# Performance work log

Hardware: AMD Instinct MI355X
Metric: run time of the kernel (lower is better)

Reference implementation:

```python
import math
import jax, jax.numpy as jnp
from jax import lax

D_MODEL = 1024
BATCH = 4
SEQ = 4096
DEPTH = 1
DEC_BATCH = 8
DEC_SEQ = 16
PAST_LEN = 4096

CHUNK = 64
Q_BLOCK = 128
ROPE_THETA = 10000.0
EPS = 1e-6
NEG = -1e30
MACARON = 0.5
D_FF = 2816
ATT_HEADS = 4
ATT_DH = 64
ATT_QK_W = ATT_HEADS * 2 * ATT_DH
ATT_V_W = ATT_HEADS * 2 * ATT_DH
RW_HEAD = 64
RW_W = D_MODEL // 2
RW_HEADS = RW_W // RW_HEAD
W_LORA = 64
A_LORA = 64
G_LORA = 128
SHIFT_W = 3 * RW_W + W_LORA + A_LORA + G_LORA
LNX_EPS = 64e-5
GATE_W = 2 * D_MODEL
IN_W = 2 * ATT_QK_W + ATT_V_W + SHIFT_W + GATE_W


def rms_norm(x, g, eps=EPS):
    xf = x.astype(jnp.float32)
    y = xf * lax.rsqrt(jnp.mean(xf * xf, axis=-1, keepdims=True) + eps)
    return (y * g.astype(jnp.float32)).astype(x.dtype)


def swiglu(x, w_in, w_out):
    gate, up = jnp.split(x @ w_in, 2, axis=-1)
    return (jax.nn.silu(gate) * up) @ w_out


def sandwich_ffn(x, pre_g, w_in, w_out, post_g):
    return x + MACARON * rms_norm(swiglu(rms_norm(x, pre_g), w_in, w_out), post_g)


def rope(x, pos):
    half = ATT_DH // 2
    inv = ROPE_THETA ** (-jnp.arange(half, dtype=jnp.float32) / half)
    ang = pos.astype(jnp.float32)[:, None] * inv[None, :]
    cos = jnp.cos(ang)[None, :, None, None, :]
    sin = jnp.sin(ang)[None, :, None, None, :]
    xf = x.astype(jnp.float32)
    x1, x2 = xf[..., :half], xf[..., half:]
    return jnp.concatenate([x1 * cos - x2 * sin, x1 * sin + x2 * cos], axis=-1).astype(x.dtype)


def diff_core(q, k, v, lam, mask):
    s = jnp.einsum('bqhmd,bkhmd->bhmqk', q, k).astype(jnp.float32) * (ATT_DH ** -0.5)
    if mask is not None:
        s = jnp.where(mask, s, NEG)
    pr = jax.nn.softmax(s, axis=-1)
    a = pr[:, :, 0] - lam * pr[:, :, 1]
    return jnp.einsum('bhqk,bkhe->bqhe', a, v.astype(jnp.float32))


def diff_attention(z_q, z_k, z_v, pos, lam, lam_init, subln_g, cache_k, cache_v):
    B, T, _ = z_q.shape
    q = rope(z_q.reshape(B, T, ATT_HEADS, 2, ATT_DH), pos)
    k = rope(z_k.reshape(B, T, ATT_HEADS, 2, ATT_DH), pos)
    v = z_v.reshape(B, T, ATT_HEADS, 2 * ATT_DH)
    if cache_k is None:
        nb = T // Q_BLOCK
        qb = jnp.moveaxis(q.reshape(B, nb, Q_BLOCK, ATT_HEADS, 2, ATT_DH), 1, 0)
        key_chunk = jnp.arange(T) // CHUNK

        def block(args):
            qi, bi = args
            q_chunk = (bi * Q_BLOCK + jnp.arange(Q_BLOCK)) // CHUNK
            mask = key_chunk[None, :] <= q_chunk[:, None]
            return diff_core(qi, k, v, lam, mask)

        o = lax.map(block, (qb, jnp.arange(nb)))
        o = jnp.moveaxis(o, 0, 1).reshape(B, T, ATT_HEADS, 2 * ATT_DH)
    else:
        keys = jnp.concatenate([cache_k.astype(k.dtype), k], axis=1)
        vals = jnp.concatenate([cache_v.astype(v.dtype), v], axis=1)
        o = diff_core(q, keys, vals, lam, None)
    o = o * lax.rsqrt(jnp.mean(o * o, axis=-1, keepdims=True) + EPS) * subln_g.astype(jnp.float32) * (1.0 - lam_init)
    return o.reshape(B, T, ATT_V_W).astype(z_v.dtype), k, v


def wkv7_scan(r, decay, k, v, kk, a, S0):
    def step(S, inp):
        r_t, w_t, k_t, v_t, kk_t, a_t = inp
        sa = jnp.einsum('bhij,bhj->bhi', S, -kk_t)
        S = S * w_t[:, :, None, :] + sa[..., None] * (kk_t * a_t)[:, :, None, :] + v_t[..., None] * k_t[:, :, None, :]
        y = jnp.einsum('bhij,bhj->bhi', S, r_t)
        return S, y

    xs = tuple(jnp.moveaxis(t, 1, 0) for t in (r, decay, k, v, kk, a))
    S, ys = lax.scan(step, S0, xs)
    return jnp.moveaxis(ys, 0, 1), S


def rwkv7_branch(z_rw, S0, shift0, p):
    B, T, _ = z_rw.shape
    prev = jnp.concatenate([shift0.astype(z_rw.dtype), z_rw[:, :-1]], axis=1)
    zs = (z_rw + (prev - z_rw) * p['rwkv_mu']).astype(jnp.float32)
    r, k, v, zw, za, zg = jnp.split(zs, [RW_W, 2 * RW_W, 3 * RW_W, 3 * RW_W + W_LORA, 3 * RW_W + W_LORA + A_LORA], axis=-1)
    w = -jax.nn.softplus(-(p['rwkv_w0'].astype(jnp.float32) + jnp.tanh(zw) @ p['rwkv_w2'].astype(jnp.float32))) - 0.5
    decay = jnp.exp(-jnp.exp(w))
    a = jax.nn.sigmoid(p['rwkv_a0'].astype(jnp.float32) + za @ p['rwkv_a2'].astype(jnp.float32))
    g = jax.nn.sigmoid(zg) @ p['rwkv_g2'].astype(jnp.float32)
    heads = lambda t: t.reshape(B, T, RW_HEADS, RW_HEAD)
    kk = heads(k * p['rwkv_k_k'].astype(jnp.float32))
    kk = kk / jnp.maximum(jnp.sqrt(jnp.sum(kk * kk, axis=-1, keepdims=True)), 1e-12)
    k = k * (1.0 + (a - 1.0) * p['rwkv_k_a'].astype(jnp.float32))
    rh, kh, vh, ah, dh = heads(r), heads(k), heads(v), heads(a), heads(decay)
    y, S = wkv7_scan(rh, dh, kh, vh, kk, ah, S0.astype(jnp.float32))
    mu = jnp.mean(y, axis=-1, keepdims=True)
    var = jnp.mean(jnp.square(y - mu), axis=-1, keepdims=True)
    y = ((y - mu) * lax.rsqrt(var + LNX_EPS)).reshape(B, T, RW_W)
    y = y * p['rwkv_lnx_g'].astype(jnp.float32) + p['rwkv_lnx_b'].astype(jnp.float32)
    bonus = jnp.sum(rh * kh * p['rwkv_r_k'].astype(jnp.float32), axis=-1, keepdims=True) * vh
    out = (y + bonus.reshape(B, T, RW_W)) * g
    return out.astype(z_rw.dtype), S, z_rw[:, -1:]


def layer(x, pos, l, p, cache_k, cache_v, S0, shift0):
    h = sandwich_ffn(x, p['ffn1_pre_g'], p['ffn1_w_in'], p['ffn1_w_out'], p['ffn1_post_g'])
    u = rms_norm(h, p['mix_pre_g'])
    z = u @ p['w_in']
    o1 = ATT_QK_W
    o2 = 2 * ATT_QK_W
    o3 = o2 + ATT_V_W
    o4 = o3 + SHIFT_W
    z_q, z_k, z_v, z_rw, z_g = jnp.split(z, [o1, o2, o3, o4], axis=-1)
    lam_init = 0.8 - 0.6 * math.exp(-0.3 * l)
    f32 = lambda t: t.astype(jnp.float32)
    lam = (jnp.exp(jnp.sum(f32(p['att_lambda_q1']) * f32(p['att_lambda_k1'])))
           - jnp.exp(jnp.sum(f32(p['att_lambda_q2']) * f32(p['att_lambda_k2']))) + lam_init)
    o_att, k_rows, v_rows = diff_attention(z_q, z_k, z_v, pos, lam, lam_init, p['att_subln_g'], cache_k, cache_v)
    o_rw, S, shift = rwkv7_branch(z_rw, S0, shift0, p)
    gate_att, gate_rw = jnp.split(jax.nn.sigmoid(z_g), 2, axis=-1)
    merged = gate_att * (o_att @ p['w_o_att']) + gate_rw * (o_rw @ p['w_o_rwkv'])
    h = h + rms_norm(merged @ p['w_out'], p['mix_post_g'])
    y = sandwich_ffn(h, p['ffn2_pre_g'], p['ffn2_w_in'], p['ffn2_w_out'], p['ffn2_post_g'])
    return y, k_rows, v_rows, S, shift


def setup_inputs(seed: int = 0) -> dict:
    key = jax.random.key(seed)
    ks = iter(jax.random.split(key, 48))
    L = DEPTH

    def nrm(shape, scale):
        return scale * jax.random.normal(next(ks), shape, jnp.float32)

    def gain(n):
        return 1.0 + nrm((L, n), 0.05)

    return {
        'x_prompt': nrm((BATCH, SEQ, D_MODEL), 1.0),
        'x_sample': nrm((DEC_BATCH, DEC_SEQ, D_MODEL), 1.0),
        'cache_att_k': nrm((L, DEC_BATCH, PAST_LEN, ATT_HEADS, 2, ATT_DH), 1.0),
        'cache_att_v': nrm((L, DEC_BATCH, PAST_LEN, ATT_HEADS, 2 * ATT_DH), 1.0),
        'state_rwkv': nrm((L, DEC_BATCH, RW_HEADS, RW_HEAD, RW_HEAD), 0.3),
        'state_shift': nrm((L, DEC_BATCH, 1, SHIFT_W), 1.0),
        'ffn1_pre_g': gain(D_MODEL),
        'ffn1_w_in': nrm((L, D_MODEL, 2 * D_FF), D_MODEL ** -0.5),
        'ffn1_w_out': nrm((L, D_FF, D_MODEL), D_FF ** -0.5),
        'ffn1_post_g': gain(D_MODEL),
        'mix_pre_g': gain(D_MODEL),
        'w_in': nrm((L, D_MODEL, IN_W), D_MODEL ** -0.5),
        'att_lambda_q1': nrm((L, ATT_DH), 0.1),
        'att_lambda_k1': nrm((L, ATT_DH), 0.1),
        'att_lambda_q2': nrm((L, ATT_DH), 0.1),
        'att_lambda_k2': nrm((L, ATT_DH), 0.1),
        'att_subln_g': gain(2 * ATT_DH),
        'rwkv_mu': jax.random.uniform(next(ks), (L, SHIFT_W), jnp.float32),
        'rwkv_w0': jax.random.uniform(next(ks), (L, RW_W), jnp.float32, minval=-6.0, maxval=0.0),
        'rwkv_w2': nrm((L, W_LORA, RW_W), 0.5 * W_LORA ** -0.5),
        'rwkv_a0': nrm((L, RW_W), 0.1),
        'rwkv_a2': nrm((L, A_LORA, RW_W), 0.5 * A_LORA ** -0.5),
        'rwkv_g2': nrm((L, G_LORA, RW_W), G_LORA ** -0.5),
        'rwkv_k_k': 0.85 + nrm((L, RW_W), 0.05),
        'rwkv_k_a': 1.0 + nrm((L, RW_W), 0.05),
        'rwkv_r_k': nrm((L, RW_HEADS, RW_HEAD), 0.1),
        'rwkv_lnx_g': gain(RW_W),
        'rwkv_lnx_b': nrm((L, RW_W), 0.02),
        'w_o_att': nrm((L, ATT_V_W, D_MODEL), ATT_V_W ** -0.5),
        'w_o_rwkv': nrm((L, RW_W, D_MODEL), RW_W ** -0.5),
        'w_out': nrm((L, D_MODEL, D_MODEL), D_MODEL ** -0.5),
        'mix_post_g': gain(D_MODEL),
        'ffn2_pre_g': gain(D_MODEL),
        'ffn2_w_in': nrm((L, D_MODEL, 2 * D_FF), D_MODEL ** -0.5),
        'ffn2_w_out': nrm((L, D_FF, D_MODEL), D_FF ** -0.5),
        'ffn2_post_g': gain(D_MODEL),
    }


def reference(x_prompt, x_sample, cache_att_k, cache_att_v, state_rwkv, state_shift,
              ffn1_pre_g, ffn1_w_in, ffn1_w_out, ffn1_post_g, mix_pre_g, w_in,
              att_lambda_q1, att_lambda_k1, att_lambda_q2, att_lambda_k2, att_subln_g,
              rwkv_mu, rwkv_w0, rwkv_w2, rwkv_a0, rwkv_a2, rwkv_g2, rwkv_k_k, rwkv_k_a,
              rwkv_r_k, rwkv_lnx_g, rwkv_lnx_b, w_o_att, w_o_rwkv, w_out, mix_post_g,
              ffn2_pre_g, ffn2_w_in, ffn2_w_out, ffn2_post_g):
    Bp, Tp, _ = x_prompt.shape
    Bs, Ts, _ = x_sample.shape
    past = cache_att_k.shape[2]
    pos_p = jnp.arange(Tp)
    pos_s = past + jnp.arange(Ts)
    xp, xs = x_prompt, x_sample
    kp_l, vp_l, sp_l, shp_l = [], [], [], []
    ks_l, vs_l, ss_l, shs_l = [], [], [], []
    for l in range(DEPTH):
        p = dict(
            ffn1_pre_g=ffn1_pre_g[l], ffn1_w_in=ffn1_w_in[l], ffn1_w_out=ffn1_w_out[l], ffn1_post_g=ffn1_post_g[l],
            mix_pre_g=mix_pre_g[l], w_in=w_in[l],
            att_lambda_q1=att_lambda_q1[l], att_lambda_k1=att_lambda_k1[l],
            att_lambda_q2=att_lambda_q2[l], att_lambda_k2=att_lambda_k2[l], att_subln_g=att_subln_g[l],
            rwkv_mu=rwkv_mu[l], rwkv_w0=rwkv_w0[l], rwkv_w2=rwkv_w2[l], rwkv_a0=rwkv_a0[l], rwkv_a2=rwkv_a2[l],
            rwkv_g2=rwkv_g2[l], rwkv_k_k=rwkv_k_k[l], rwkv_k_a=rwkv_k_a[l], rwkv_r_k=rwkv_r_k[l],
            rwkv_lnx_g=rwkv_lnx_g[l], rwkv_lnx_b=rwkv_lnx_b[l],
            w_o_att=w_o_att[l], w_o_rwkv=w_o_rwkv[l], w_out=w_out[l], mix_post_g=mix_post_g[l],
            ffn2_pre_g=ffn2_pre_g[l], ffn2_w_in=ffn2_w_in[l], ffn2_w_out=ffn2_w_out[l], ffn2_post_g=ffn2_post_g[l],
# ... rest of the reference not shown
```

## Files before the change

kernel.hip:

```cpp
#include <hip/hip_runtime.h>
#include <hip/hip_cooperative_groups.h>
#include <cstdio>
#include <cstdint>
namespace cg = cooperative_groups;
namespace pg8 {
#define PG8_LAS __attribute__((address_space(3)))
typedef unsigned short bf16_t;
typedef short bf16x8 __attribute__((ext_vector_type(8)));
typedef float f32x4 __attribute__((ext_vector_type(4)));
typedef unsigned u32x4 __attribute__((ext_vector_type(4)));
constexpr int BM = 256, BK = 64, HALF = 128, HTB = HALF * BK * 2  , STAGE_BYTES = 8 * HTB, NXCD = 8, WGM = 8;

__host__ __device__ __forceinline__ int lds_byte(int r, int c) { const int st = (r >> 4) * 2 + (c >> 5), rr = r & 15, cc = c & 31, ob = rr * 64 + cc * 2; return st * 1024 + (ob ^ (((ob >> 9) & 1) << 5)); }
__host__ __device__ __forceinline__ void stage_rc(int b, int& R, int& C) { const int st = b / 1024, sb = b % 1024, swz = sb ^ (((sb >> 9) & 1) << 5); R = (st >> 1) * 16 + swz / 64; C = (st & 1) * 32 + (swz % 64) / 2; }
__host__ __device__ __forceinline__ int perm32(int rho) { const int n = rho >> 4, i = rho & 15; return 8 * (i >> 2) + 4 * n + (i & 3); }

struct Unit { int pm, pn; };
struct Gemm { const bf16_t* A; const bf16_t* Bt; int M, N, K, ld; };

struct StaticOrder {
    int nM, nN, nwg, G, c;
    __host__ __device__ void init(int M, int N, int G_, int c_) { nM = M / BM; nN = N / BM; nwg = nM * nN; G = G_; c = c_; }
    __host__ __device__ bool next(int i, Unit& u) const {
        const long L = (long)i * G + c; if (L >= nwg) return false;
// ... 675 lines not shown
    *(LAS u32x4*)(L + kso) = k0; *(LAS u32x4*)(L + kso + 32 * KS_STRIDE) = k1; *(LAS u32x2*)(L + vso) = (u32x2){v0.x, v0.y}; *(LAS u32x2*)(L + vso2) = (u32x2){v0.z, v0.w}; *(LAS u32x2*)(L + vso + 64 * VS_STRIDE) = (u32x2){v1.x, v1.y}; *(LAS u32x2*)(L + vso2 + 64 * VS_STRIDE) = (u32x2){v1.z, v1.w};
    __syncthreads();
    for (int kt = 0; kt < nkb; ++kt) {
        const LAS bf16_t* Lc = L + (kt & 1) * ATT_BUF;
        LAS bf16_t* Ln = L + ((kt + 1) & 1) * ATT_BUF;
        const bool more = kt + 1 < nkb;
        if (more) { const bf16_t* kn = kg + (size_t)(kt + 1) * 64 * 512; const bf16_t* vn = vg + (kt + 1) * 64;
            k0 = *(const u32x4*)kn; k1 = *(const u32x4*)(kn + 32 * 512); v0 = *(const u32x4*)vn; v1 = *(const u32x4*)(vn + (size_t)64 * TP); }
        if (kt < nkt) {
            bf16x8 bP[2][2];
            const LAS bf16_t* kl = Lc + q * KS_STRIDE + 8 * g;
            att_qk(A, [&](int mm, int ks, int t) { return *(const LAS bf16x8*)(kl + t * 16 * KS_STRIDE + mm * 64 + ks * 32); }, bq, 64, g, bP);
            const LAS bf16_t* vl = Lc + 64 * KS_STRIDE + q * VS_STRIDE + 8 * g;
#pragma unroll
            for (int d = 0; d < 8; ++d)
#pragma unroll
                for (int k2 = 0; k2 < 2; ++k2) {
                    const bf16x8 vf = *(const LAS bf16x8*)(vl + d * 16 * VS_STRIDE + 32 * k2);
                    A.O[0][d] = MFMA16(vf, bP[0][k2], A.O[0][d]); A.O[1][d] = MFMA16(vf, bP[1][k2], A.O[1][d]);
                }
        }
        if (more) { *(LAS u32x4*)(Ln + kso) = k0; *(LAS u32x4*)(Ln + kso + 32 * KS_STRIDE) = k1; *(LAS u32x2*)(Ln + vso) = (u32x2){v0.x, v0.y}; *(LAS u32x2*)(Ln + vso2) = (u32x2){v0.z, v0.w}; *(LAS u32x2*)(Ln + vso + 64 * VS_STRIDE) = (u32x2){v1.x, v1.y}; *(LAS u32x2*)(Ln + vso2 + 64 * VS_STRIDE) = (u32x2){v1.z, v1.w}; }
        __syncthreads();
    }
    float l0 = A.l[0], l1 = A.l[1];
    l0 += __shfl_xor(l0, 16); l0 += __shfl_xor(l0, 32); l1 += __shfl_xor(l1, 16); l1 += __shfl_xor(l1, 32);
    const float lam = att_lambda(p, lane);
    att_final(A, l0, l1, lam, p.in(16), qrow, g);
}
__device__ __forceinline__ bf16x8 cvt8(const float* s) {
    const f32x4 a = *(const f32x4*)s, b = *(const f32x4*)(s + 4);
    u32x4 w; w.x = pk2(a[0], a[1]); w.y = pk2(a[2], a[3]); w.z = pk2(b[0], b[1]); w.w = pk2(b[2], b[3]);
    return __builtin_bit_cast(bf16x8, w);
}
__device__ __forceinline__ void att_sample_unit(const Ctx& p, int bs, int h, LAS unsigned char* lds) {
    const int tid = threadIdx.x, lane = tid & 63, wave = __builtin_amdgcn_readfirstlane(tid >> 6), q = lane & 15, g = lane >> 4;
    bf16_t* QB = (bf16_t*)(p.ws() + WS_QB);
    const int row = MPR + bs * 16 + q;
    bf16_t* qrow = QB + (size_t)row * 512 + h * 128;
    bf16x8 bq[2][2];
#pragma unroll
    for (int mm = 0; mm < 2; ++mm)
#pragma unroll
        for (int ks = 0; ks < 2; ++ks) bq[mm][ks] = *(const bf16x8*)(qrow + mm * 64 + ks * 32 + 8 * g);
    AttAcc A; att_init(A);
    for (int kt = wave; kt < 65; kt += 8) {
        const bool isnew = kt == 64;
        const float* kb = isnew ? p.out() + O_KS + (size_t)bs * 16 * 512 : p.in(2) + ((size_t)bs * PAST + kt * 64) * 512;
        const float* vb = isnew ? p.out() + O_VS + (size_t)bs * 16 * 512 : p.in(3) + ((size_t)bs * PAST + kt * 64) * 512;
        const int nvalid = isnew ? 16 : 64;
        bf16x8 bP[2][2];
        att_qk(A, [&](int mm, int ks, int t) { const int key = min(16 * t + q, nvalid - 1); return cvt8(kb + (key * 512 + h * 128 + mm * 64 + ks * 32 + 8 * g)); }, bq, nvalid, g, bP);
#pragma unroll
        for (int k2 = 0; k2 < 2; ++k2)
#pragma unroll
            for (int dp = 0; dp < 4; ++dp) {
                float v[2][8];
#pragma unroll
                for (int dd = 0; dd < 2; ++dd)
#pragma unroll
                    for (int e = 0; e < 8; ++e) { const int key = min(32 * k2 + (e >> 2) * 16 + 4 * g + (e & 3), nvalid - 1); v[dd][e] = vb[key * 512 + h * 128 + 16 * (2 * dp + dd) + q]; }
#pragma unroll
                for (int dd = 0; dd < 2; ++dd) { const int d = 2 * dp + dd;
                    u32x4 w; w.x = pk2(v[dd][0], v[dd][1]); w.y = pk2(v[dd][2], v[dd][3]); w.z = pk2(v[dd][4], v[dd][5]); w.w = pk2(v[dd][6], v[dd][7]);
                    const bf16x8 vf = __builtin_bit_cast(bf16x8, w);
                    A.O[0][d] = MFMA16(vf, bP[0][k2], A.O[0][d]); A.O[1][d] = MFMA16(vf, bP[1][k2], A.O[1][d]); }
                asm volatile("" ::: "memory");
            }
    }
    float l0 = A.l[0], l1 = A.l[1];
    l0 += __shfl_xor(l0, 16); l0 += __shfl_xor(l0, 32); l1 += __shfl_xor(l1, 16); l1 += __shfl_xor(l1, 32);
    LAS float* Ob = (LAS float*)lds; LAS float* ML = Ob + 8 * 2 * 8 * 4 * 64;
#pragma unroll
    for (int mm = 0; mm < 2; ++mm)
#pragma unroll
        for (int d = 0; d < 8; ++d)
#pragma unroll
            for (int r = 0; r < 4; ++r) Ob[((((wave * 2 + mm) * 8 + d) * 4 + r) << 6) + lane] = A.O[mm][d][r];
    ML[(wave * 4 + 0) * 64 + lane] = A.m[0]; ML[(wave * 4 + 1) * 64 + lane] = A.m[1]; ML[(wave * 4 + 2) * 64 + lane] = l0; ML[(wave * 4 + 3) * 64 + lane] = l1;
    __syncthreads();
    {
        float ms0 = -1e30f, ms1 = -1e30f;
#pragma unroll
        for (int w = 0; w < 8; ++w) { ms0 = fmaxf(ms0, ML[(w * 4 + 0) * 64 + lane]); ms1 = fmaxf(ms1, ML[(w * 4 + 1) * 64 + lane]); }
        float L0 = 0.f, L1 = 0.f; f32x4 o0 = (f32x4){0.f, 0.f, 0.f, 0.f}, o1 = o0;
#pragma unroll
        for (int w = 0; w < 8; ++w) {
            const float f0 = fexp2(ML[(w * 4 + 0) * 64 + lane] - ms0), f1 = fexp2(ML[(w * 4 + 1) * 64 + lane] - ms1);
            L0 += ML[(w * 4 + 2) * 64 + lane] * f0; L1 += ML[(w * 4 + 3) * 64 + lane] * f1;
#pragma unroll
            for (int r = 0; r < 4; ++r) { o0[r] += Ob[((((w * 2 + 0) * 8 + wave) * 4 + r) << 6) + lane] * f0; o1[r] += Ob[((((w * 2 + 1) * 8 + wave) * 4 + r) << 6) + lane] * f1; }
        }
        const float lam = att_lambda(p, lane);
        const f32x4 o = o0 * (1.f / L0) - o1 * (lam / L1);
        float ss = (o[0] * o[0] + o[1] * o[1]) + (o[2] * o[2] + o[3] * o[3]);
        ss += __shfl_xor(ss, 16); ss += __shfl_xor(ss, 32);
        LAS float* SS = ML + 8 * 4 * 64;
        SS[wave * 64 + lane] = ss;
        __syncthreads();
        float tot = 0.f;
#pragma unroll
        for (int w = 0; w < 8; ++w) tot += SS[w * 64 + lane];
        const float rs = 0.8f / sqrtf(tot * (1.f / 128.f) + EPS);
        const f32x4 gg = *(const f32x4*)(p.in(16) + 16 * wave + 4 * g);
        u32x2 wv; wv.x = pk2(o[0] * rs * gg[0], o[1] * rs * gg[1]); wv.y = pk2(o[2] * rs * gg[2], o[3] * rs * gg[3]);
        *(u32x2*)(qrow + 16 * wave + 4 * g) = wv;
    }
    __syncthreads();
}

template <int CTRL> __device__ __forceinline__ float dpp_add(float x) {
    return x + __builtin_bit_cast(float, __builtin_amdgcn_update_dpp(0, __builtin_bit_cast(int, x), CTRL, 0xf, 0xf, true));
}
__device__ __forceinline__ float sum16(float x) { x = dpp_add<0xB1>(x); x = dpp_add<0x4E>(x); x = dpp_add<0x141>(x); x = dpp_add<0x140>(x); return x; }
__device__ __forceinline__ float sum8(float x) { x = dpp_add<0xB1>(x); x = dpp_add<0x4E>(x); x = dpp_add<0x141>(x); return x; }
__device__ __forceinline__ void unpack4(const u32x2 w, float (&f)[4]) { f[0] = bflo(w.x); f[1] = bfhi(w.x); f[2] = bflo(w.y); f[3] = bfhi(w.y); }
__device__ __forceinline__ void zshift4(const Ctx& p, const bf16_t* ZRW, int row, int c, const float (&mu)[4], float (&o)[4]) {
    float z[4], pv[4];
    unpack4(*(const u32x2*)(ZRW + (size_t)row * SHW + c), z);
    bool first; int bsmp = 0;
    if (row < MPR) first = (row & (TP - 1)) == 0; else { first = ((row - MPR) & 15) == 0; bsmp = (row - MPR) >> 4; }
    if (!first) unpack4(*(const u32x2*)(ZRW + (size_t)(row - 1) * SHW + c), pv);
    else if (row < MPR) { pv[0] = 0.f; pv[1] = 0.f; pv[2] = 0.f; pv[3] = 0.f; }
    else { const f32x4 s0 = *(const f32x4*)(p.in(5) + (size_t)bsmp * SHW + c); pv[0] = s0[0]; pv[1] = s0[1]; pv[2] = s0[2]; pv[3] = s0[3]; }
#pragma unroll
    for (int e = 0; e < 4; ++e) o[e] = z[e] + (pv[e] - z[e]) * mu[e];
}
constexpr int SCH = 32, SBUF_F = SCH * 320 + 16 * SCH, YP_F = SCH * 16 * 8;
struct ScanOps { f32x4 w, kk, ka, kp, rr; float v; };
__device__ __forceinline__ void scan_load(ScanOps& o, const LAS float* OP, int t) {
    o.w = *(const LAS f32x4*)(OP + t * 320); o.kk = *(const LAS f32x4*)(OP + t * 320 + 64); o.ka = *(const LAS f32x4*)(OP + t * 320 + 128);
    o.kp = *(const LAS f32x4*)(OP + t * 320 + 192); o.rr = *(const LAS f32x4*)(OP + t * 320 + 256);
}
__device__ __forceinline__ void scan_step(f32x4& S, const ScanOps& o, LAS float* yp) {
    f32x2 S0 = {S[0], S[1]}, S1 = {S[2], S[3]};
    const f32x2 k0 = {o.kk[0], o.kk[1]}, k1 = {o.kk[2], o.kk[3]};
    f32x2 t = S0 * k0; t = S1 * k1 + t;
    const float sa = -sum16(t[0] + t[1]);
    const f32x2 sav = {sa, sa}, vv = {o.v, o.v};
    const f32x2 a0 = {o.ka[0], o.ka[1]}, a1 = {o.ka[2], o.ka[3]}, p0 = {o.kp[0], o.kp[1]}, p1 = {o.kp[2], o.kp[3]}, w0 = {o.w[0], o.w[1]}, w1 = {o.w[2], o.w[3]};
    f32x2 u0 = a0 * sav; u0 = p0 * vv + u0; S0 = S0 * w0 + u0;
    f32x2 u1 = a1 * sav; u1 = p1 * vv + u1; S1 = S1 * w1 + u1;
    const f32x2 r0 = {o.rr[0], o.rr[1]}, r1 = {o.rr[2], o.rr[3]};
    f32x2 y = S0 * r0; y = S1 * r1 + y;
    *yp = dpp_add<0xB1>(y[0] + y[1]);
    S = (f32x4){S0[0], S0[1], S1[0], S1[1]};
}
__device__ __forceinline__ void scan_unit(const Ctx& p, int chain, int rq, LAS unsigned char* lds) {
    const int tid = threadIdx.x, lane = tid & 63, wave = __builtin_amdgcn_readfirstlane(tid >> 6);
    const bool smp = chain >= 32;
    const int cb = smp ? (chain - 32) >> 3 : chain >> 3, h = chain & 7, T = smp ? TS : TP, row0 = smp ? MPR + cb * TS : cb * TP;
    const int nch = (T + SCH - 1) / SCH;
    const bf16_t* ZRW = (const bf16_t*)(p.ws() + WS_ZRW);
    const float* DEC = (const float*)(p.ws() + WS_DEC); const bf16_t* AB = (const bf16_t*)(p.ws() + WS_ABUF);
    bf16_t* ORW = (bf16_t*)(p.ws() + WS_ORW);
    LAS float* B0 = (LAS float*)lds; LAS float* YB = B0 + 2 * SBUF_F;
    __syncthreads();
    if (wave >= 4) {
        const int ht = tid - 256, tt = ht >> 3, cg8 = ht & 7, c0 = h * 64 + 8 * cg8;
        const bool hasv = cg8 < 2;
        const int vx = hasv ? 1024 + h * 64 + 16 * rq + 8 * cg8 : c0;
        float mur[8], muk[8], muv[8], kkc[8], kac[8];
#pragma unroll
        for (int e = 0; e < 8; ++e) { mur[e] = p.in(17)[c0 + e]; muk[e] = p.in(17)[512 + c0 + e]; kkc[e] = p.in(23)[c0 + e]; kac[e] = p.in(24)[c0 + e]; muv[e] = p.in(17)[vx + e]; }
        struct HReg { u32x4 zr, zrp, zk, zkp, ab, zv, zvp; f32x4 d0, d1; };
        auto issue = [&](HReg& R, int c) {
            const int row = row0 + c * SCH + tt, rp = row > 0 ? row - 1 : 0;
            R.zr = *(const u32x4*)(ZRW + (size_t)row * SHW + c0); R.zrp = *(const u32x4*)(ZRW + (size_t)rp * SHW + c0);
            R.zk = *(const u32x4*)(ZRW + (size_t)row * SHW + 512 + c0); R.zkp = *(const u32x4*)(ZRW + (size_t)rp * SHW + 512 + c0);
            R.ab = *(const u32x4*)(AB + (size_t)row * 512 + c0); R.d0 = *(const f32x4*)(DEC + (size_t)row * 512 + c0); R.d1 = *(const f32x4*)(DEC + (size_t)row * 512 + c0 + 4);
            R.zv = *(const u32x4*)(ZRW + (size_t)row * SHW + vx); R.zvp = *(const u32x4*)(ZRW + (size_t)rp * SHW + vx);
        };
        auto commit = [&](const HReg& R, int c) {
            float zr[8], pr[8], zk[8], pk[8], a[8], zv[8], pv[8];
            unpack8(R.zr, zr); unpack8(R.zrp, pr); unpack8(R.zk, zk); unpack8(R.zkp, pk); unpack8(R.ab, a); unpack8(R.zv, zv); unpack8(R.zvp, pv);
            if (c == 0 && tt == 0) {
#pragma unroll
                for (int e = 0; e < 8; ++e) { pr[e] = 0.f; pk[e] = 0.f; pv[e] = 0.f; }
                if (smp) { const float* s0 = p.in(5) + (size_t)cb * SHW;
#pragma unroll
                    for (int e = 0; e < 8; ++e) { pr[e] = s0[c0 + e]; pk[e] = s0[512 + c0 + e]; pv[e] = s0[vx + e]; } }
            }
            float r[8], k[8], kk[8], n2 = 0.f;
#pragma unroll
            for (int e = 0; e < 8; ++e) { r[e] = zr[e] + (pr[e] - zr[e]) * mur[e]; k[e] = zk[e] + (pk[e] - zk[e]) * muk[e]; kk[e] = k[e] * kkc[e]; n2 += kk[e] * kk[e]; }
            n2 = sum8(n2);
            const float inv = __builtin_amdgcn_rsqf(fmaxf(n2, 1e-24f));
            float ka[8], kp[8];
#pragma unroll
            for (int e = 0; e < 8; ++e) { kk[e] *= inv; ka[e] = kk[e] * a[e]; kp[e] = k[e] * (1.f + (a[e] - 1.f) * kac[e]); }
            LAS float* OP = B0 + (c & 1) * SBUF_F + tt * 320 + 8 * cg8;
            *(LAS f32x4*)(OP) = R.d0; *(LAS f32x4*)(OP + 4) = R.d1;
            *(LAS f32x4*)(OP + 64) = (f32x4){kk[0], kk[1], kk[2], kk[3]}; *(LAS f32x4*)(OP + 68) = (f32x4){kk[4], kk[5], kk[6], kk[7]};
            *(LAS f32x4*)(OP + 128) = (f32x4){ka[0], ka[1], ka[2], ka[3]}; *(LAS f32x4*)(OP + 132) = (f32x4){ka[4], ka[5], ka[6], ka[7]};
            *(LAS f32x4*)(OP + 192) = (f32x4){kp[0], kp[1], kp[2], kp[3]}; *(LAS f32x4*)(OP + 196) = (f32x4){kp[4], kp[5], kp[6], kp[7]};
            *(LAS f32x4*)(OP + 256) = (f32x4){r[0], r[1], r[2], r[3]}; *(LAS f32x4*)(OP + 260) = (f32x4){r[4], r[5], r[6], r[7]};
            if (hasv) { LAS float* VW = B0 + (c & 1) * SBUF_F + SCH * 320 + (8 * cg8) * SCH + tt;
#pragma unroll
                for (int e = 0; e < 8; ++e) VW[e * SCH] = zv[e] + (pv[e] - zv[e]) * muv[e]; }
        };
        auto yout = [&](int c) {
            const LAS float* Y = YB + (c & 1) * YP_F + (tt * 16 + 2 * cg8) * 8;
            const f32x4 y0 = *(const LAS f32x4*)Y, y1 = *(const LAS f32x4*)(Y + 4), y2 = *(const LAS f32x4*)(Y + 8), y3 = *(const LAS f32x4*)(Y + 12);
            const f32x4 ya = y0 + y1, yb = y2 + y3;
            if (c * SCH + tt < T) *(unsigned*)(ORW + (size_t)(row0 + c * SCH + tt) * 512 + h * 64 + 16 * rq + 2 * cg8) = pk2((ya[0] + ya[1]) + (ya[2] + ya[3]), (yb[0] + yb[1]) + (yb[2] + yb[3]));
        };
        HReg R0, R1;
        issue(R0, 0); if (nch > 1) issue(R1, 1);
        for (int ci = 0; ci <= nch; ci += 2) {
            if (ci < nch) { commit(R0, ci); if (ci + 2 < nch) issue(R0, ci + 2); }
            __syncthreads();
            if (ci > 0) yout(ci - 1);
            if (ci + 1 <= nch) {
                if (ci + 1 < nch) { commit(R1, ci + 1); if (ci + 3 < nch) issue(R1, ci + 3); }
                __syncthreads();
                yout(ci);
            }
        }
    } else {
        const int rl = lane >> 4, cl = lane & 15, il = 4 * wave + rl;
        f32x4 S;
        float* sg = (smp ? p.out() + O_SS : p.out() + O_SP) + ((size_t)(cb * 8 + h) * 64 + 16 * rq + il) * 64 + 4 * cl;
        if (smp) S = *(const f32x4*)(p.in(4) + ((size_t)(cb * 8 + h) * 64 + 16 * rq + il) * 64 + 4 * cl); else S = (f32x4){0.f, 0.f, 0.f, 0.f};
        for (int ci = 0; ci < nch; ++ci) {
            __syncthreads();
            const LAS float* OP = B0 + (ci & 1) * SBUF_F + 4 * cl;
            const LAS float* VP = B0 + (ci & 1) * SBUF_F + SCH * 320 + il * SCH;
            LAS float* Y = YB + (ci & 1) * YP_F + il * 8 + (cl >> 1);
            const int nt = min(SCH, T - ci * SCH);
            ScanOps oa, ob;
            scan_load(oa, OP, 0);
            f32x2 vv = *(const LAS f32x2*)VP;
#pragma unroll 1
            for (int t = 0; t < nt; t += 4) {
                const LAS float* OPt = OP + t * 320; LAS float* Yt = Y + t * 128;
                scan_load(ob, OPt, 1);
                oa.v = vv[0]; ob.v = vv[1];
                scan_step(S, oa, Yt);
                scan_load(oa, OPt, 2);
                vv = *(const LAS f32x2*)(VP + t + 2);
                scan_step(S, ob, Yt + 128);
                scan_load(ob, OPt, 3);
                oa.v = vv[0]; ob.v = vv[1];
                scan_step(S, oa, Yt + 256);
                scan_load(oa, OP, (t + 4) & (SCH - 1));
                vv = *(const LAS f32x2*)(VP + ((t + 4) & (SCH - 1)));
                scan_step(S, ob, Yt + 384);
            }
        }
        __syncthreads();
        *(f32x4*)sg = S;
    }
}
__device__ __forceinline__ void phase_lnpass(const Ctx& p) {
    const int tid = threadIdx.x, c8 = tid & 7, h = (tid >> 3) & 7, rr = tid >> 6, c = h * 64 + 8 * c8;
    const bf16_t* ZRW = (const bf16_t*)(p.ws() + WS_ZRW); const bf16_t* AB = (const bf16_t*)(p.ws() + WS_ABUF); const bf16_t* GG = (const bf16_t*)(p.ws() + WS_GG);
    bf16_t* ORW = (bf16_t*)(p.ws() + WS_ORW);
    float mur[8], muk[8], muv[8], kac[8], rkc[8], lg[8], lb[8];
#pragma unroll
    for (int e = 0; e < 8; ++e) { mur[e] = p.in(17)[c + e]; muk[e] = p.in(17)[512 + c + e]; muv[e] = p.in(17)[1024 + c + e]; kac[e] = p.in(24)[c + e]; rkc[e] = p.in(25)[c + e]; lg[e] = p.in(26)[c + e]; lb[e] = p.in(27)[c + e]; }
    for (int it = blockIdx.x; it < MR / 8; it += gridDim.x) {
        const int row = it * 8 + rr;
        float r[8], k[8], v[8], a[8], g[8], y[8];
        zshift8(p, ZRW, row, c, mur, r); zshift8(p, ZRW, row, 512 + c, muk, k); zshift8(p, ZRW, row, 1024 + c, muv, v);
        unpack8(*(const u32x4*)(AB + (size_t)row * 512 + c), a); unpack8(*(const u32x4*)(GG + (size_t)row * 512 + c), g); unpack8(*(const u32x4*)(ORW + (size_t)row * 512 + c), y);
        float bon = 0.f, sy = 0.f;
#pragma unroll
        for (int e = 0; e < 8; ++e) { const float kp = k[e] * (1.f + (a[e] - 1.f) * kac[e]); bon += r[e] * kp * rkc[e]; sy += y[e]; }
        bon = sum8(bon);
        const float mu = sum8(sy) * (1.f / 64.f);
        float var = 0.f;
#pragma unroll
        for (int e = 0; e < 8; ++e) { y[e] -= mu; var += y[e] * y[e]; }
        var = sum8(var) * (1.f / 64.f);
        const float rs = 1.f / sqrtf(var + LNX_EPS);
        float o[8];
#pragma unroll
        for (int e = 0; e < 8; ++e) o[e] = (y[e] * rs * lg[e] + lb[e] + bon * v[e]) * g[e];
        u32x4 w; w.x = pk2(o[0], o[1]); w.y = pk2(o[2], o[3]); w.z = pk2(o[4], o[5]); w.w = pk2(o[6], o[7]);
        *(u32x4*)(ORW + (size_t)row * 512 + c) = w;
    }
}

__device__ __forceinline__ void ffn2_weights(const Ctx& p, LAS unsigned char* lds) {
    const int tid = threadIdx.x, lane = tid & 63, wave = __builtin_amdgcn_readfirstlane(tid >> 6);
    unsigned char* ws = p.ws();
    LAS float* scr = (LAS float*)(lds + wave * 16384);
    constexpr int I7 = 16 * 176, I8 = 44 * 32;
    __syncthreads();
    for (int it = ((int)blockIdx.x - 128) * 8 + wave; it < I7 + I8; it += 128 * 8) {
        int r = it;
        if (r < I7) { const int kb = r / 176, nb = r % 176; transpose_item(p.in(33), DM, NFF, (bf16_t*)(ws + WS_W3T), 64 * kb, 32 * nb, map_w1(32 * nb), scr, lane); continue; } r -= I7;
        { const int kb = r / 32, nb = r % 32; transpose_item(p.in(34), DFF, DM, (bf16_t*)(ws + WS_W4T), 64 * kb, 32 * nb, 32 * nb, scr, lane); }
    }
}
__device__ __forceinline__ void phase_mixer(const Ctx& p, LAS unsigned char* lds) {
    if (blockIdx.x < 128) scan_unit(p, blockIdx.x >> 2, blockIdx.x & 3, lds);
    else { const int u0 = (blockIdx.x - 128) * 2; scan_unit(p, 32 + (u0 >> 2), u0 & 3, lds); scan_unit(p, 32 + ((u0 + 1) >> 2), (u0 + 1) & 3, lds); }
    if (blockIdx.x < 128) return;
    unsigned* ctr = (unsigned*)(p.ws() + WS_CTR);
// ... 118 lines not shown
        __builtin_amdgcn_fence(__ATOMIC_ACQUIRE, "agent");
        asm volatile("s_waitcnt vmcnt(0)" ::: "memory");
    }
    __syncthreads();
}
template <class Epi> __device__ __forceinline__ void run_gemm(LAS unsigned char* lds, const bf16_t* A, const bf16_t* Bt, int N, int K, const Epi& E, int M = MP) {
    pg8::Gemm g{A, Bt, M, N, K, K}; pg8::StaticOrder S; S.init(M, N, (int)gridDim.x, (int)blockIdx.x);
    pg8::gemm_phase<Epi, pg8::StaticOrder, true, true>(lds, g, S, E);
}
struct OneUnit { int pn; bool on;
    __device__ __forceinline__ bool next(int i, pg8::Unit& u) const { if (i > 0 || !on) return false; u.pm = 0; u.pn = pn; return true; }
    __device__ __forceinline__ void a_ready(const pg8::Unit&) const {}
    __device__ __forceinline__ void done(const pg8::Unit&) const {} };
struct EpiPart {
    static constexpr bool PERM = false, AFTER_DRAIN = false;
    float* O;
    __device__ __forceinline__ void operator()(const f32x4 (&acc)[2][2][4][2], const Unit& u, int wr, int wc, int fr, int fq) const {
        const int col0 = u.pn * 256 + wc * 32 + 4 * fq;
#pragma unroll
        for (int m = 0; m < 4; ++m) {
            const int row = wr * 64 + m * 16 + fr;
#pragma unroll
            for (int bj = 0; bj < 2; ++bj)
#pragma unroll
                for (int n = 0; n < 2; ++n) *(f32x4*)(O + (size_t)row * DM + col0 + bj * 128 + n * 16) = acc[0][bj][m][n];
            asm volatile("" ::: "memory");
        }
    }
};
constexpr size_t WS_PART = 240 * MiB;
constexpr int KSL = 256;
__device__ __forceinline__ void run_gemm_sample(LAS unsigned char* lds, const bf16_t* A, const bf16_t* Bt, int K, float* PART) {
    const int c = (int)blockIdx.x, ns = K / KSL, ks = c >> 2;
    OneUnit S{c & 3, c < 4 * ns};
    pg8::Gemm g{A + (size_t)MPR * K + (size_t)ks * KSL, Bt + (size_t)ks * KSL, 256, DM, KSL, K};
    EpiPart E{PART + (size_t)ks * 128 * DM};
    pg8::gemm_phase<EpiPart, OneUnit, false, true>(lds, g, S, E);
}

__global__ void __launch_bounds__(512) fwd_kernel(Params prm) {
    extern __shared__ __attribute__((aligned(16))) unsigned char lds_raw[];
    LAS unsigned char* lds = (LAS unsigned char*)lds_raw;
    cg::grid_group grid = cg::this_grid();
    const int lo = prm.ph_lo, hi = prm.ph_hi;
    {   LAS unsigned long long* tab = (LAS unsigned long long*)(lds + 141 * 1024);
        if (threadIdx.x < 36) tab[threadIdx.x] = (unsigned long long)prm.in[threadIdx.x];
        if (threadIdx.x == 36) tab[36] = (unsigned long long)prm.out;
        if (threadIdx.x == 37) tab[37] = (unsigned long long)prm.ws;
        __syncthreads(); }
    Ctx p{(const LAS unsigned*)(lds + 141 * 1024)};
volatile LAS unsigned* bst = (volatile LAS unsigned*)(lds + 142 * 1024);
    if (threadIdx.x < 2) bst[threadIdx.x] = 0u;
    __syncthreads();
    XcdBarrier bar = xcd_barrier_post((unsigned*)(p.ws() + WS_CTR) + 1024, bst);
#define ws (p.ws())
#define IN(k) (lo <= (k) && (k) < hi)
#define SEAM(k) do { if (IN(k) && IN((k) + 1)) xcd_barrier(bar); } while (0)
    unsigned nbar = 0;
    if (IN(0)) { phase_prologue(p, lds); } if (IN(0) && IN(1)) grid.sync();
    if (IN(1)) { EpiSwiglu E{(bf16_t*)(ws + WS_G)}; run_gemm(lds, (const bf16_t*)(ws + WS_XN), (const bf16_t*)(ws + WS_W1T), NFF, DM, E);
        { constexpr int NFULL = (MP / 256) * (NFF / 256) - 5 * 256;
          if ((int)blockIdx.x >= NFULL) prologue_part2(p, lds, (int)blockIdx.x - NFULL, 256 - NFULL); } } SEAM(1);
    if (IN(2)) { EpiF32 E{(float*)(ws + WS_F)}; run_gemm(lds, (const bf16_t*)(ws + WS_G), (const bf16_t*)(ws + WS_W2T), DM, DFF, E, MPR); run_gemm_sample(lds, (const bf16_t*)(ws + WS_G), (const bf16_t*)(ws + WS_W2T), DFF, (float*)(ws + WS_PART)); } SEAM(2);
    if (IN(3)) { phase_rowpass(p, (const float*)(ws + WS_F), 1, 0.5f, p.in(9), p.in(10), (bf16_t*)(ws + WS_XN), (const float*)(ws + WS_PART), DFF / KSL); } SEAM(3);
    if (IN(4)) { EpiZ E{p.out(), (bf16_t*)(ws + WS_QB), (bf16_t*)(ws + WS_KB), (bf16_t*)(ws + WS_VT), (bf16_t*)(ws + WS_ZRW), (bf16_t*)(ws + WS_GATE), (const f32x2*)(ws + WS_TAB)};
        run_gemm(lds, (const bf16_t*)(ws + WS_XN), (const bf16_t*)(ws + WS_WINT), INW, DM, E); } SEAM(4);
    if (IN(5)) { phase_lora(p, lds); } SEAM(5);
    if (IN(6)) { phase_mixer(p, lds);
        if (blockIdx.x >= 128) {
            sub_barrier(p, 128u);
            EpiGate1 E{(bf16_t*)(ws + WS_KB), (const bf16_t*)(ws + WS_GATE)};
            pg8::Gemm g{(const bf16_t*)(ws + WS_QB), (const bf16_t*)(ws + WS_WAT), MP, DM, 512, 512}; pg8::StaticOrder S; S.init(MP, DM, 128, (int)blockIdx.x - 128);
            pg8::gemm_phase<EpiGate1, pg8::StaticOrder, true, true>(lds, g, S, E);
        } } SEAM(6);
    if (IN(14)) { phase_lnpass(p); } if (IN(14) && IN(7)) xcd_barrier(bar);
    if (IN(8)) { EpiGate2 E{(const bf16_t*)(ws + WS_KB), (const bf16_t*)(ws + WS_GATE), (bf16_t*)(ws + WS_MG)}; run_gemm(lds, (const bf16_t*)(ws + WS_ORW), (const bf16_t*)(ws + WS_WRT), DM, 512, E); } SEAM(8);
    if (IN(9)) { EpiF32 E{(float*)(ws + WS_T)}; run_gemm(lds, (const bf16_t*)(ws + WS_MG), (const bf16_t*)(ws + WS_WOT), DM, DM, E, MPR); run_gemm_sample(lds, (const bf16_t*)(ws + WS_MG), (const bf16_t*)(ws + WS_WOT), DM, (float*)(ws + WS_PART)); } SEAM(9);
    if (IN(10)) { phase_rowpass(p, (const float*)(ws + WS_T), 0, 1.0f, p.in(31), p.in(32), (bf16_t*)(ws + WS_XN), (const float*)(ws + WS_PART), DM / KSL); } SEAM(10);
    if (IN(11)) { EpiSwiglu E{(bf16_t*)(ws + WS_G)}; run_gemm(lds, (const bf16_t*)(ws + WS_XN), (const bf16_t*)(ws + WS_W3T), NFF, DM, E); } SEAM(11);
    if (IN(12)) { EpiF32 E{(float*)(ws + WS_F)}; run_gemm(lds, (const bf16_t*)(ws + WS_G), (const bf16_t*)(ws + WS_W4T), DM, DFF, E, MPR); run_gemm_sample(lds, (const bf16_t*)(ws + WS_G), (const bf16_t*)(ws + WS_W4T), DFF, (float*)(ws + WS_PART)); } SEAM(12);
    if (IN(13)) { phase_rowpass(p, (const float*)(ws + WS_F), 0, 0.5f, p.in(35), nullptr, nullptr, (const float*)(ws + WS_PART), DFF / KSL); }
#undef IN
#undef SEAM
#undef ws
}

extern "C" void kernel_launch(void* const* d_in, const int* in_sizes, int n_in, void* d_out, int out_size, void* d_ws, size_t ws_size, hipStream_t stream) {
    static int grid = 0;
    if (grid == 0) {
        int dev = 0, cus = 0, per_cu = 0;
        (void)hipGetDevice(&dev);
        (void)hipDeviceGetAttribute(&cus, hipDeviceAttributeMultiprocessorCount, dev);
        (void)hipFuncSetAttribute((const void*)fwd_kernel, hipFuncAttributeMaxDynamicSharedMemorySize, LDS_BYTES);
        if (hipOccupancyMaxActiveBlocksPerMultiprocessor(&per_cu, (const void*)fwd_kernel, 512, LDS_BYTES) != hipSuccess || per_cu < 1) per_cu = 1;
        (void)hipGetLastError();
        grid = cus * per_cu;
        if (grid <= 0) grid = 256;
        if (n_in != 36 || (size_t)out_size != O_END || ws_size < WS_NEED) { fprintf(stderr, "kernel_launch: unexpected sizes n_in %d out %d ws %zu (need %zu)\n", n_in, out_size, ws_size, (size_t)WS_NEED); grid = -1; }
    }
    if (grid < 0) return;
    Params p{};
    for (int i = 0; i < 36; ++i) p.in[i] = (const float*)d_in[i];
    p.out = (float*)d_out; p.ws = (unsigned char*)d_ws;
    (void)hipMemsetAsync((unsigned char*)d_ws + WS_CTR, 0, 4096 + 3456 * 4, stream);
#if SINGLE_LAUNCH
    p.ph_lo = 0; p.ph_hi = NPHASE;
    void* args[] = {&p};
    hipError_t e = hipLaunchCooperativeKernel((const void*)fwd_kernel, dim3(grid), dim3(512), args, LDS_BYTES, stream);
    if (e != hipSuccess) fprintf(stderr, "cooperative launch failed: %s (grid %d)\n", hipGetErrorString(e), grid);
#else
    for (int ph = 0; ph < NPHASE; ++ph) { p.ph_lo = ph; p.ph_hi = ph + 1; hipLaunchKernelGGL(fwd_kernel, dim3(grid), dim3(512), LDS_BYTES, stream, p); }
#endif
}
```

Measured before the change: 1.570 ms.

## Halve scan chunk, widen scan lanes, reorder PV loads, zero counters in-kernel

The RWKV scan's helper waves now handle 4 columns each instead of 8, and the scan chunk drops from 32 to 16 tokens. Per-lane partial outputs are summed in the output pass rather than with a DPP reduction inside the serial step. The attention PV loop is reordered to load V and issue its MFMAs per output column, which shortens each V load group. The host memset of the barrier counters is dropped and block 0 zeroes them before the first grid sync, removing a separate launch. This relies on nothing touching the counters before that sync, and the shorter chunks add barriers per token.

New measurement: 1.563 ms. Within noise of the previous version (-0.4%).

```diff
diff --git a/kernel.hip b/kernel.hip
--- a/kernel.hip
+++ b/kernel.hip
@@ -751,20 +751,16 @@
         bf16x8 bP[2][2];
         att_qk(A, [&](int mm, int ks, int t) { const int key = min(16 * t + q, nvalid - 1); return cvt8(kb + (key * 512 + h * 128 + mm * 64 + ks * 32 + 8 * g)); }, bq, nvalid, g, bP);
 #pragma unroll
-        for (int k2 = 0; k2 < 2; ++k2)
-#pragma unroll
-            for (int dp = 0; dp < 4; ++dp) {
-                float v[2][8];
-#pragma unroll
-                for (int dd = 0; dd < 2; ++dd)
-#pragma unroll
-                    for (int e = 0; e < 8; ++e) { const int key = min(32 * k2 + (e >> 2) * 16 + 4 * g + (e & 3), nvalid - 1); v[dd][e] = vb[key * 512 + h * 128 + 16 * (2 * dp + dd) + q]; }
-#pragma unroll
-                for (int dd = 0; dd < 2; ++dd) { const int d = 2 * dp + dd;
-                    u32x4 w; w.x = pk2(v[dd][0], v[dd][1]); w.y = pk2(v[dd][2], v[dd][3]); w.z = pk2(v[dd][4], v[dd][5]); w.w = pk2(v[dd][6], v[dd][7]);
-                    const bf16x8 vf = __builtin_bit_cast(bf16x8, w);
-                    A.O[0][d] = MFMA16(vf, bP[0][k2], A.O[0][d]); A.O[1][d] = MFMA16(vf, bP[1][k2], A.O[1][d]); }
-                asm volatile("" ::: "memory");
+        for (int d = 0; d < 8; ++d)
+#pragma unroll
+            for (int k2 = 0; k2 < 2; ++k2) {
+                float v[8];
+#pragma unroll
+                for (int e = 0; e < 8; ++e) { const int key = min(32 * k2 + (e >> 2) * 16 + 4 * g + (e & 3), nvalid - 1); v[e] = vb[key * 512 + h * 128 + 16 * d + q]; }
+                u32x4 w; w.x = pk2(v[0], v[1]); w.y = pk2(v[2], v[3]); w.z = pk2(v[4], v[5]); w.w = pk2(v[6], v[7]);
+                const bf16x8 vf = __builtin_bit_cast(bf16x8, w);
+                A.O[0][d] = MFMA16(vf, bP[0][k2], A.O[0][d]); A.O[1][d] = MFMA16(vf, bP[1][k2], A.O[1][d]);
+                if (k2 == 1 && (d & 1)) asm volatile("" ::: "memory");
             }
     }
     float l0 = A.l[0], l1 = A.l[1];
@@ -825,9 +821,9 @@
 #pragma unroll
     for (int e = 0; e < 4; ++e) o[e] = z[e] + (pv[e] - z[e]) * mu[e];
 }
-constexpr int SCH = 32, SBUF_F = SCH * 320 + 16 * SCH, YP_F = SCH * 16 * 8;
+constexpr int SCH = 16, SBUF_F = SCH * (320 + 16), YP_F = SCH * 16 * 16;
 struct ScanOps { f32x4 w, kk, ka, kp, rr; float v; };
-__device__ __forceinline__ void scan_load(ScanOps& o, const LAS float* OP, int t) {
+__device__ __forceinline__ void scan_load(ScanOps& o, const LAS float* OP, const LAS float* VP, int t) {
     o.w = *(const LAS f32x4*)(OP + t * 320); o.kk = *(const LAS f32x4*)(OP + t * 320 + 64); o.ka = *(const LAS f32x4*)(OP + t * 320 + 128);
     o.kp = *(const LAS f32x4*)(OP + t * 320 + 192); o.rr = *(const LAS f32x4*)(OP + t * 320 + 256);
 }
@@ -842,67 +838,70 @@
     f32x2 u1 = a1 * sav; u1 = p1 * vv + u1; S1 = S1 * w1 + u1;
     const f32x2 r0 = {o.rr[0], o.rr[1]}, r1 = {o.rr[2], o.rr[3]};
     f32x2 y = S0 * r0; y = S1 * r1 + y;
-    *yp = dpp_add<0xB1>(y[0] + y[1]);
+    *yp = y[0] + y[1];
     S = (f32x4){S0[0], S0[1], S1[0], S1[1]};
 }
 __device__ __forceinline__ void scan_unit(const Ctx& p, int chain, int rq, LAS unsigned char* lds) {
     const int tid = threadIdx.x, lane = tid & 63, wave = __builtin_amdgcn_readfirstlane(tid >> 6);
     const bool smp = chain >= 32;
     const int cb = smp ? (chain - 32) >> 3 : chain >> 3, h = chain & 7, T = smp ? TS : TP, row0 = smp ? MPR + cb * TS : cb * TP;
-    const int nch = (T + SCH - 1) / SCH;
+    const int nch = T / SCH;
     const bf16_t* ZRW = (const bf16_t*)(p.ws() + WS_ZRW);
     const float* DEC = (const float*)(p.ws() + WS_DEC); const bf16_t* AB = (const bf16_t*)(p.ws() + WS_ABUF);
     bf16_t* ORW = (bf16_t*)(p.ws() + WS_ORW);
     LAS float* B0 = (LAS float*)lds; LAS float* YB = B0 + 2 * SBUF_F;
     __syncthreads();
     if (wave >= 4) {
-        const int ht = tid - 256, tt = ht >> 3, cg8 = ht & 7, c0 = h * 64 + 8 * cg8;
-        const bool hasv = cg8 < 2;
-        const int vx = hasv ? 1024 + h * 64 + 16 * rq + 8 * cg8 : c0;
-        float mur[8], muk[8], muv[8], kkc[8], kac[8];
-#pragma unroll
-        for (int e = 0; e < 8; ++e) { mur[e] = p.in(17)[c0 + e]; muk[e] = p.in(17)[512 + c0 + e]; kkc[e] = p.in(23)[c0 + e]; kac[e] = p.in(24)[c0 + e]; muv[e] = p.in(17)[vx + e]; }
-        struct HReg { u32x4 zr, zrp, zk, zkp, ab, zv, zvp; f32x4 d0, d1; };
+        const int ht = tid - 256, tt = ht >> 4, cg4 = ht & 15, c0 = h * 64 + 4 * cg4;
+        float mur[4], muk[4], muv[4], kkc[4], kac[4];
+#pragma unroll
+        for (int e = 0; e < 4; ++e) { mur[e] = p.in(17)[c0 + e]; muk[e] = p.in(17)[512 + c0 + e]; kkc[e] = p.in(23)[c0 + e]; kac[e] = p.in(24)[c0 + e]; }
+        const int vc0 = h * 64 + 16 * rq + 4 * (cg4 & 3);
+#pragma unroll
+        for (int e = 0; e < 4; ++e) muv[e] = p.in(17)[1024 + vc0 + e];
+        const bool hasv = cg4 < 4;
+        struct HReg { u32x2 zr, zrp, zk, zkp, ab, zv, zvp; f32x4 dec; };
         auto issue = [&](HReg& R, int c) {
             const int row = row0 + c * SCH + tt, rp = row > 0 ? row - 1 : 0;
-            R.zr = *(const u32x4*)(ZRW + (size_t)row * SHW + c0); R.zrp = *(const u32x4*)(ZRW + (size_t)rp * SHW + c0);
-            R.zk = *(const u32x4*)(ZRW + (size_t)row * SHW + 512 + c0); R.zkp = *(const u32x4*)(ZRW + (size_t)rp * SHW + 512 + c0);
-            R.ab = *(const u32x4*)(AB + (size_t)row * 512 + c0); R.d0 = *(const f32x4*)(DEC + (size_t)row * 512 + c0); R.d1 = *(const f32x4*)(DEC + (size_t)row * 512 + c0 + 4);
-            R.zv = *(const u32x4*)(ZRW + (size_t)row * SHW + vx); R.zvp = *(const u32x4*)(ZRW + (size_t)rp * SHW + vx);
+            R.zr = *(const u32x2*)(ZRW + (size_t)row * SHW + c0); R.zrp = *(const u32x2*)(ZRW + (size_t)rp * SHW + c0);
+            R.zk = *(const u32x2*)(ZRW + (size_t)row * SHW + 512 + c0); R.zkp = *(const u32x2*)(ZRW + (size_t)rp * SHW + 512 + c0);
+            R.ab = *(const u32x2*)(AB + (size_t)row * 512 + c0); R.dec = *(const f32x4*)(DEC + (size_t)row * 512 + c0);
+            R.zv = (u32x2){0u, 0u}; R.zvp = (u32x2){0u, 0u};
+            if (hasv) { R.zv = *(const u32x2*)(ZRW + (size_t)row * SHW + 1024 + vc0); R.zvp = *(const u32x2*)(ZRW + (size_t)rp * SHW + 1024 + vc0); }
         };
         auto commit = [&](const HReg& R, int c) {
-            float zr[8], pr[8], zk[8], pk[8], a[8], zv[8], pv[8];
-            unpack8(R.zr, zr); unpack8(R.zrp, pr); unpack8(R.zk, zk); unpack8(R.zkp, pk); unpack8(R.ab, a); unpack8(R.zv, zv); unpack8(R.zvp, pv);
+            float zr[4], pr[4], zk[4], pk[4], a[4], zv[4], pv[4];
+            unpack4(R.zr, zr); unpack4(R.zrp, pr); unpack4(R.zk, zk); unpack4(R.zkp, pk); unpack4(R.ab, a); unpack4(R.zv, zv); unpack4(R.zvp, pv);
             if (c == 0 && tt == 0) {
 #pragma unroll
-                for (int e = 0; e < 8; ++e) { pr[e] = 0.f; pk[e] = 0.f; pv[e] = 0.f; }
+                for (int e = 0; e < 4; ++e) { pr[e] = 0.f; pk[e] = 0.f; pv[e] = 0.f; }
                 if (smp) { const float* s0 = p.in(5) + (size_t)cb * SHW;
 #pragma unroll
-                    for (int e = 0; e < 8; ++e) { pr[e] = s0[c0 + e]; pk[e] = s0[512 + c0 + e]; pv[e] = s0[vx + e]; } }
+                    for (int e = 0; e < 4; ++e) { pr[e] = s0[c0 + e]; pk[e] = s0[512 + c0 + e]; pv[e] = s0[1024 + vc0 + e]; } }
             }
-            float r[8], k[8], kk[8], n2 = 0.f;
-#pragma unroll
-            for (int e = 0; e < 8; ++e) { r[e] = zr[e] + (pr[e] - zr[e]) * mur[e]; k[e] = zk[e] + (pk[e] - zk[e]) * muk[e]; kk[e] = k[e] * kkc[e]; n2 += kk[e] * kk[e]; }
-            n2 = sum8(n2);
+            float r[4], k[4], kk[4], n2 = 0.f;
+#pragma unroll
+            for (int e = 0; e < 4; ++e) { r[e] = zr[e] + (pr[e] - zr[e]) * mur[e]; k[e] = zk[e] + (pk[e] - zk[e]) * muk[e]; kk[e] = k[e] * kkc[e]; n2 += kk[e] * kk[e]; }
+            n2 = sum16(n2);
             const float inv = __builtin_amdgcn_rsqf(fmaxf(n2, 1e-24f));
-            float ka[8], kp[8];
-#pragma unroll
-            for (int e = 0; e < 8; ++e) { kk[e] *= inv; ka[e] = kk[e] * a[e]; kp[e] = k[e] * (1.f + (a[e] - 1.f) * kac[e]); }
-            LAS float* OP = B0 + (c & 1) * SBUF_F + tt * 320 + 8 * cg8;
-            *(LAS f32x4*)(OP) = R.d0; *(LAS f32x4*)(OP + 4) = R.d1;
-            *(LAS f32x4*)(OP + 64) = (f32x4){kk[0], kk[1], kk[2], kk[3]}; *(LAS f32x4*)(OP + 68) = (f32x4){kk[4], kk[5], kk[6], kk[7]};
-            *(LAS f32x4*)(OP + 128) = (f32x4){ka[0], ka[1], ka[2], ka[3]}; *(LAS f32x4*)(OP + 132) = (f32x4){ka[4], ka[5], ka[6], ka[7]};
-            *(LAS f32x4*)(OP + 192) = (f32x4){kp[0], kp[1], kp[2], kp[3]}; *(LAS f32x4*)(OP + 196) = (f32x4){kp[4], kp[5], kp[6], kp[7]};
-            *(LAS f32x4*)(OP + 256) = (f32x4){r[0], r[1], r[2], r[3]}; *(LAS f32x4*)(OP + 260) = (f32x4){r[4], r[5], r[6], r[7]};
-            if (hasv) { LAS float* VW = B0 + (c & 1) * SBUF_F + SCH * 320 + (8 * cg8) * SCH + tt;
-#pragma unroll
-                for (int e = 0; e < 8; ++e) VW[e * SCH] = zv[e] + (pv[e] - zv[e]) * muv[e]; }
+            float ka[4], kp[4];
+#pragma unroll
+            for (int e = 0; e < 4; ++e) { kk[e] *= inv; ka[e] = kk[e] * a[e]; kp[e] = k[e] * (1.f + (a[e] - 1.f) * kac[e]); }
+            LAS float* OP = B0 + (c & 1) * SBUF_F + tt * 320 + 4 * cg4;
+            *(LAS f32x4*)(OP) = R.dec;
+            *(LAS f32x4*)(OP + 64) = (f32x4){kk[0], kk[1], kk[2], kk[3]};
+            *(LAS f32x4*)(OP + 128) = (f32x4){ka[0], ka[1], ka[2], ka[3]};
+            *(LAS f32x4*)(OP + 192) = (f32x4){kp[0], kp[1], kp[2], kp[3]};
+            *(LAS f32x4*)(OP + 256) = (f32x4){r[0], r[1], r[2], r[3]};
+            if (hasv) { LAS float* VW = B0 + (c & 1) * SBUF_F + SCH * 320 + (4 * cg4) * 16 + tt;
+#pragma unroll
+                for (int e = 0; e < 4; ++e) VW[e * 16] = zv[e] + (pv[e] - zv[e]) * muv[e]; }
         };
         auto yout = [&](int c) {
-            const LAS float* Y = YB + (c & 1) * YP_F + (tt * 16 + 2 * cg8) * 8;
+            const LAS float* Y = YB + (c & 1) * YP_F + (tt * 16 + cg4) * 16;
             const f32x4 y0 = *(const LAS f32x4*)Y, y1 = *(const LAS f32x4*)(Y + 4), y2 = *(const LAS f32x4*)(Y + 8), y3 = *(const LAS f32x4*)(Y + 12);
-            const f32x4 ya = y0 + y1, yb = y2 + y3;
-            if (c * SCH + tt < T) *(unsigned*)(ORW + (size_t)(row0 + c * SCH + tt) * 512 + h * 64 + 16 * rq + 2 * cg8) = pk2((ya[0] + ya[1]) + (ya[2] + ya[3]), (yb[0] + yb[1]) + (yb[2] + yb[3]));
+            const f32x4 ys = (y0 + y1) + (y2 + y3);
+            ORW[(size_t)(row0 + c * SCH + tt) * 512 + h * 64 + 16 * rq + cg4] = f2bf((ys[0] + ys[1]) + (ys[2] + ys[3]));
         };
         HReg R0, R1;
         issue(R0, 0); if (nch > 1) issue(R1, 1);
@@ -924,27 +923,19 @@
         for (int ci = 0; ci < nch; ++ci) {
             __syncthreads();
             const LAS float* OP = B0 + (ci & 1) * SBUF_F + 4 * cl;
-            const LAS float* VP = B0 + (ci & 1) * SBUF_F + SCH * 320 + il * SCH;
-            LAS float* Y = YB + (ci & 1) * YP_F + il * 8 + (cl >> 1);
-            const int nt = min(SCH, T - ci * SCH);
+            const LAS float* VP = B0 + (ci & 1) * SBUF_F + SCH * 320 + il * 16;
+            LAS float* Y = YB + (ci & 1) * YP_F + il * 16 + cl;
             ScanOps oa, ob;
-            scan_load(oa, OP, 0);
+            scan_load(oa, OP, VP, 0);
             f32x2 vv = *(const LAS f32x2*)VP;
 #pragma unroll 1
-            for (int t = 0; t < nt; t += 4) {
-                const LAS float* OPt = OP + t * 320; LAS float* Yt = Y + t * 128;
-                scan_load(ob, OPt, 1);
+            for (int t = 0; t < SCH; t += 2) {
+                scan_load(ob, OP, VP, t + 1);
                 oa.v = vv[0]; ob.v = vv[1];
-                scan_step(S, oa, Yt);
-                scan_load(oa, OPt, 2);
-                vv = *(const LAS f32x2*)(VP + t + 2);
-                scan_step(S, ob, Yt + 128);
-                scan_load(ob, OPt, 3);
-                oa.v = vv[0]; ob.v = vv[1];
-                scan_step(S, oa, Yt + 256);
-                scan_load(oa, OP, (t + 4) & (SCH - 1));
-                vv = *(const LAS f32x2*)(VP + ((t + 4) & (SCH - 1)));
-                scan_step(S, ob, Yt + 384);
+                scan_step(S, oa, Y + t * 256);
+                scan_load(oa, OP, VP, (t + 2) & (SCH - 1));
+                vv = *(const LAS f32x2*)(VP + ((t + 2) & (SCH - 1)));
+                scan_step(S, ob, Y + (t + 1) * 256);
             }
         }
         __syncthreads();
@@ -1169,12 +1160,16 @@
 volatile LAS unsigned* bst = (volatile LAS unsigned*)(lds + 142 * 1024);
     if (threadIdx.x < 2) bst[threadIdx.x] = 0u;
     __syncthreads();
-    XcdBarrier bar = xcd_barrier_post((unsigned*)(p.ws() + WS_CTR) + 1024, bst);
+    XcdBarrier bar; bar.bar = (unsigned*)(p.ws() + WS_CTR) + 1024; bar.x = 0; bar.st = bst;
 #define ws (p.ws())
 #define IN(k) (lo <= (k) && (k) < hi)
 #define SEAM(k) do { if (IN(k) && IN((k) + 1)) xcd_barrier(bar); } while (0)
     unsigned nbar = 0;
-    if (IN(0)) { phase_prologue(p, lds); } if (IN(0) && IN(1)) grid.sync();
+    if (IN(0)) {
+        if (blockIdx.x == 0) for (int i = threadIdx.x; i < 1024 + 3456; i += 512) ((unsigned*)(ws + WS_CTR))[i] = 0u;
+        phase_prologue(p, lds); }
+    if (IN(0) && IN(1)) grid.sync();
+    bar = xcd_barrier_post((unsigned*)(ws + WS_CTR) + 1024, bst);
     if (IN(1)) { EpiSwiglu E{(bf16_t*)(ws + WS_G)}; run_gemm(lds, (const bf16_t*)(ws + WS_XN), (const bf16_t*)(ws + WS_W1T), NFF, DM, E);
         { constexpr int NFULL = (MP / 256) * (NFF / 256) - 5 * 256;
           if ((int)blockIdx.x >= NFULL) prologue_part2(p, lds, (int)blockIdx.x - NFULL, 256 - NFULL); } } SEAM(1);
@@ -1219,7 +1214,6 @@
     Params p{};
     for (int i = 0; i < 36; ++i) p.in[i] = (const float*)d_in[i];
     p.out = (float*)d_out; p.ws = (unsigned char*)d_ws;
-    (void)hipMemsetAsync((unsigned char*)d_ws + WS_CTR, 0, 4096 + 3456 * 4, stream);
 #if SINGLE_LAUNCH
     p.ph_lo = 0; p.ph_hi = NPHASE;
     void* args[] = {&p};
```
